# Performance work log

Hardware: AMD Instinct MI355X
Metric: run time of the kernel (lower is better)

The kernel has to match this reference:

```python
import jax, jax.numpy as jnp
from jax import lax
import numpy as np

D_MODEL = 1024
BATCH = 16
SEQ = 2048
DEPTH = 2
DEC_BATCH = 2
DEC_SEQ = 16384

GRID_W = 64
HEAD_DIM = 64
EPS = 1e-6
A_Q_HEADS = 8
A_KV_HEADS = 2
ROPE_THETA = 10000.0
Q_BLOCK = 128
B_PATTERNS = ((128, 1), (512, 4), (2048, 16))
B_BRANCHES = len(B_PATTERNS)
B_HEADS = 4
C_HEADS = 16
C_WIN_ROWS = 8
C_WIN_COLS = 16
C_COL_BLOCK = 16
C_SLAB = 32
X_HEADS = 4
X_HEAD_DIM = D_MODEL // X_HEADS
MEM_TOKENS = 256
D_FF = ((8 * D_MODEL + 3 * 256 - 1) // (3 * 256)) * 256
A_Q_W = A_Q_HEADS * HEAD_DIM
A_KV_W = A_KV_HEADS * HEAD_DIM
B_QKV_W = 3 * B_BRANCHES * B_HEADS * HEAD_DIM
IN_AB = A_Q_W + 2 * A_KV_W + B_QKV_W
OUT_AB = A_Q_W + B_HEADS * HEAD_DIM
IN_C = 3 * C_HEADS * HEAD_DIM
OUT_C = C_HEADS * HEAD_DIM


def _rms_norm(x, g):
    xf = x.astype(jnp.float32)
    y = xf * lax.rsqrt(jnp.mean(xf * xf, axis=-1, keepdims=True) + EPS)
    return (y * g.astype(jnp.float32)).astype(x.dtype)


def _alibi_slopes(n):
    return jnp.exp2(-8.0 * jnp.arange(1, n + 1, dtype=jnp.float32) / n)


def _axial_rope_tables(n_tok):
    t = jnp.arange(n_tok, dtype=jnp.int32)
    row = (t // GRID_W).astype(jnp.float32)
    col = (t % GRID_W).astype(jnp.float32)
    axis_dim = HEAD_DIM // 2
    inv_freq = ROPE_THETA ** (-jnp.arange(0, axis_dim, 2, dtype=jnp.float32) / axis_dim)
    ang = jnp.concatenate([row[:, None] * inv_freq, col[:, None] * inv_freq], axis=-1)
    return jnp.cos(ang), jnp.sin(ang)


def _apply_rope(x, cos, sin):
    x2 = x.reshape(*x.shape[:-1], HEAD_DIM // 2, 2)
    xr, xi = x2[..., 0], x2[..., 1]
    c = cos[None, :, None, :].astype(x.dtype)
    s = sin[None, :, None, :].astype(x.dtype)
    return jnp.stack([xr * c - xi * s, xr * s + xi * c], axis=-1).reshape(x.shape)


def _gqa_block_attention(q, k, v):
    bn, s_len = q.shape[:2]
    grp = A_Q_HEADS // A_KV_HEADS
    nb = s_len // Q_BLOCK
    qb = q.reshape(bn, nb, Q_BLOCK, A_KV_HEADS, grp, HEAD_DIM).transpose(1, 0, 2, 3, 4, 5)
    scale = HEAD_DIM ** -0.5

    def one_block(qi):
        s = jnp.einsum('bqkgd,bskd->bkgqs', qi, k, preferred_element_type=jnp.float32) * scale
        p = jax.nn.softmax(s, axis=-1).astype(v.dtype)
        return jnp.einsum('bkgqs,bskd->bqkgd', p, v)

    o = lax.map(one_block, qb)
    return o.transpose(1, 0, 2, 3, 4, 5).reshape(bn, s_len, A_Q_HEADS * HEAD_DIM)


def _dilated_branch(q, k, v, dil, half, slopes):
    bn, s_len, nh, dh = q.shape
    L = s_len // dil
    nb = -(-L // half)
    Lp = nb * half

    def to_strided(x):
        return x.reshape(bn, L, dil, nh, dh).transpose(0, 2, 1, 3, 4).reshape(bn * dil, L, nh, dh)

    qs, ks, vs = to_strided(q), to_strided(k), to_strided(v)
    qb = jnp.pad(qs, ((0, 0), (0, Lp - L), (0, 0), (0, 0))).reshape(bn * dil, nb, half, nh, dh)

    def bands(x):
        xp = jnp.pad(x, ((0, 0), (half, Lp - L + half), (0, 0), (0, 0)))
        return jnp.concatenate(
            [xp[:, o:o + Lp].reshape(bn * dil, nb, half, nh, dh) for o in (0, half, 2 * half)], axis=2)

    kb, vb = bands(ks), bands(vs)
    qi = np.arange(nb)[:, None, None] * half + np.arange(half)[None, :, None]
    kj = np.arange(nb)[:, None, None] * half + np.arange(3 * half)[None, None, :] - half
    rel = kj - qi
    valid = (np.abs(rel) <= half) & (kj >= 0) & (kj < L)
    dist = (np.abs(rel) * dil).astype(np.float32)
    s = jnp.einsum('znqhd,znkhd->znhqk', qb, kb, preferred_element_type=jnp.float32) * (dh ** -0.5)
    s = s - slopes[None, :, None, None] * dist[:, None]
    s = jnp.where(valid[:, None], s, -jnp.inf)
    lse = jax.nn.logsumexp(s, axis=-1, keepdims=True)
    p = jnp.exp(s - lse).astype(vb.dtype)
    o = jnp.einsum('znhqk,znkhd->znqhd', p, vb)
    lse = jnp.moveaxis(lse[..., 0], 2, 3)

    def from_strided(y):
        rest = y.shape[3:]
        y = y.reshape(bn, dil, Lp, *rest)[:, :, :L]
        return jnp.moveaxis(y, 1, 2).reshape(bn, s_len, *rest)

    return from_strided(o), from_strided(lse)


def _dilated_mixture(zb):
    bn, s_len = zb.shape[:2]
    slopes = _alibi_slopes(B_BRANCHES * B_HEADS).reshape(B_BRANCHES, B_HEADS)
    outs, lses = [], []
    for g, (window, dil) in enumerate(B_PATTERNS):
        o, lse = _dilated_branch(zb[:, :, 0, g], zb[:, :, 1, g], zb[:, :, 2, g],
                                 dil, window // (2 * dil), slopes[g])
        outs.append(o)
        lses.append(lse)
    wts = jax.nn.softmax(jnp.stack(lses), axis=0)
    out = jnp.sum(wts[..., None].astype(outs[0].dtype) * jnp.stack(outs), axis=0)
    return out.reshape(bn, s_len, B_HEADS * HEAD_DIM)


def _neighbourhood_attention(q, k, v, rpb):
    bn, s_len, nh, dh = q.shape
    rows = s_len // GRID_W
    kh = min(C_WIN_ROWS, rows)
    qg = q.reshape(bn, rows, GRID_W, nh, dh)
    kg = k.reshape(bn, rows, GRID_W, nh, dh)
    vg = v.reshape(bn, rows, GRID_W, nh, dh)
    n_cb = GRID_W // C_COL_BLOCK
    slab_start = np.clip(np.arange(n_cb) * C_COL_BLOCK - C_WIN_COLS // 2, 0, GRID_W - C_SLAB)
    qcol = np.arange(n_cb)[:, None] * C_COL_BLOCK + np.arange(C_COL_BLOCK)[None, :]
    cstart = np.clip(qcol - C_WIN_COLS // 2, 0, GRID_W - C_WIN_COLS)
    kcol = slab_start[:, None] + np.arange(C_SLAB)[None, :]
    col_valid = (kcol[:, None, :] >= cstart[:, :, None]) & (kcol[:, None, :] < cstart[:, :, None] + C_WIN_COLS)
    col_idx = np.clip(kcol[:, None, :] - qcol[:, :, None] + C_WIN_COLS - 1, 0, 2 * C_WIN_COLS - 2)
    col_bias = rpb[:, :, col_idx]
    scale = dh ** -0.5

    def row_fn(r):
        rs = jnp.clip(r - kh // 2, 0, rows - kh)
        kr = lax.dynamic_slice_in_dim(kg, rs, kh, axis=1)
        vr = lax.dynamic_slice_in_dim(vg, rs, kh, axis=1)
        ks = jnp.stack([kr[:, :, s0:s0 + C_SLAB] for s0 in slab_start], axis=2)
        vs = jnp.stack([vr[:, :, s0:s0 + C_SLAB] for s0 in slab_start], axis=2)
        qr = lax.dynamic_index_in_dim(qg, r, axis=1, keepdims=False).reshape(bn, n_cb, C_COL_BLOCK, nh, dh)
        s = jnp.einsum('bnqhd,binchd->bhnqic', qr, ks, preferred_element_type=jnp.float32) * scale
        ridx = rs + jnp.arange(kh) - r + (C_WIN_ROWS - 1)
        bias = jnp.take(col_bias, ridx, axis=1).transpose(0, 2, 3, 1, 4)
        s = s + bias[None].astype(jnp.float32)
        s = jnp.where(col_valid[:, :, None, :], s, -jnp.inf)
        shp = s.shape
        p = jax.nn.softmax(s.reshape(*shp[:-2], kh * C_SLAB), axis=-1).reshape(shp).astype(vs.dtype)
        o = jnp.einsum('bhnqic,binchd->bnqhd', p, vs)
        return o.reshape(bn, GRID_W, nh, dh)

    out = lax.map(row_fn, jnp.arange(rows, dtype=jnp.int32))
    return out.transpose(1, 0, 2, 3, 4).reshape(bn, s_len, nh * dh)


def _mixer_ab(h, w_in, g_qn, g_kn, w_out):
    bn, s_len, _ = h.shape
    z = h @ w_in
    qa, ka, va, zb = jnp.split(z, [A_Q_W, A_Q_W + A_KV_W, A_Q_W + 2 * A_KV_W], axis=-1)
    qa = _rms_norm(qa.reshape(bn, s_len, A_Q_HEADS, HEAD_DIM), g_qn)
    ka = _rms_norm(ka.reshape(bn, s_len, A_KV_HEADS, HEAD_DIM), g_kn)
    cos, sin = _axial_rope_tables(s_len)
    qa = _apply_rope(qa, cos, sin)
    ka = _apply_rope(ka, cos, sin)
    va = va.reshape(bn, s_len, A_KV_HEADS, HEAD_DIM)
    oa = _gqa_block_attention(qa, ka, va)
    ob = _dilated_mixture(zb.reshape(bn, s_len, 3, B_BRANCHES, B_HEADS, HEAD_DIM))
    return jnp.concatenate([oa, ob], axis=-1) @ w_out


def _mixer_c(h, w_in, rpb, w_out):
    bn, s_len, _ = h.shape
    z = (h @ w_in).reshape(bn, s_len, 3, C_HEADS, HEAD_DIM)
    return _neighbourhood_attention(z[:, :, 0], z[:, :, 1], z[:, :, 2], rpb) @ w_out


def _memory_cross_attention(h, mem, g_mem, wq, wkv, wo):
    bn, s_len, _ = h.shape
    n_mem = mem.shape[1]
    m = _rms_norm(mem, g_mem)
    q = (h @ wq).reshape(bn, s_len, X_HEADS, X_HEAD_DIM)
    kv = (m @ wkv).reshape(bn, n_mem, 2, X_HEADS, X_HEAD_DIM)
    s = jnp.einsum('bshd,bmhd->bhsm', q, kv[:, :, 0], preferred_element_type=jnp.float32) * (X_HEAD_DIM ** -0.5)
    p = jax.nn.softmax(s, axis=-1).astype(kv.dtype)
    o = jnp.einsum('bhsm,bmhd->bshd', p, kv[:, :, 1]).reshape(bn, s_len, D_MODEL)
    return o @ wo


def _swiglu(h, w_gu, w_down):
    g, u = jnp.split(h @ w_gu, 2, axis=-1)
    return (jax.nn.silu(g) * u) @ w_down


def _encoder_trunk(x, mem, g_mix, w_in_ab, g_qn, g_kn, w_out_ab, w_in_c, rpb_c, w_out_c,
                   g_xattn, g_mem, wq_x, wkv_x, wo_x, g_ffn, w_gu, w_down, g_final):
    for l in range(DEPTH):
        h = _rms_norm(x, g_mix[l])
        if l % 2 == 0:
            e = l // 2
            x = x + _mixer_ab(h, w_in_ab[e], g_qn[e], g_kn[e], w_out_ab[e])
        else:
            o = l // 2
            x = x + _mixer_c(h, w_in_c[o], rpb_c[o], w_out_c[o])
        x = x + _memory_cross_attention(_rms_norm(x, g_xattn[l]), mem, g_mem[l], wq_x[l], wkv_x[l], wo_x[l])
        x = x + _swiglu(_rms_norm(x, g_ffn[l]), w_gu[l], w_down[l])
    return _rms_norm(x, g_final)


def setup_inputs(seed: int = 0) -> dict:
    key = jax.random.key(seed)
    ks = jax.random.split(key, 24)
    f32 = jnp.float32
    n_even = (DEPTH + 1) // 2
    n_odd = DEPTH // 2

    def nrm(k, shape, scale):
        return jax.random.normal(k, shape, f32) * scale

    def gain(k, shape):
        return 1.0 + 0.05 * jax.random.normal(k, shape, f32)

    return {
        "x_prompt": nrm(ks[0], (BATCH, SEQ, D_MODEL), 1.0),
        "x_sample": nrm(ks[1], (DEC_BATCH, DEC_SEQ, D_MODEL), 1.0),
        "mem_prompt": nrm(ks[2], (BATCH, MEM_TOKENS, D_MODEL), 1.0),
        "mem_sample": nrm(ks[3], (DEC_BATCH, MEM_TOKENS, D_MODEL), 1.0),
        "g_mix": gain(ks[4], (DEPTH, D_MODEL)),
        "w_in_ab": nrm(ks[5], (n_even, D_MODEL, IN_AB), D_MODEL ** -0.5),
        "g_qn": gain(ks[6], (n_even, HEAD_DIM)),
        "g_kn": gain(ks[7], (n_even, HEAD_DIM)),
        "w_out_ab": nrm(ks[8], (n_even, OUT_AB, D_MODEL), OUT_AB ** -0.5),
        "w_in_c": nrm(ks[9], (n_odd, D_MODEL, IN_C), D_MODEL ** -0.5),
        "rpb_c": nrm(ks[10], (n_odd, C_HEADS, 2 * C_WIN_ROWS - 1, 2 * C_WIN_COLS - 1), 0.1),
        "w_out_c": nrm(ks[11], (n_odd, OUT_C, D_MODEL), OUT_C ** -0.5),
        "g_xattn": gain(ks[12], (DEPTH, D_MODEL)),
        "g_mem": gain(ks[13], (DEPTH, D_MODEL)),
        "wq_x": nrm(ks[14], (DEPTH, D_MODEL, D_MODEL), D_MODEL ** -0.5),
        "wkv_x": nrm(ks[15], (DEPTH, D_MODEL, 2 * D_MODEL), D_MODEL ** -0.5),
        "wo_x": nrm(ks[16], (DEPTH, D_MODEL, D_MODEL), D_MODEL ** -0.5),
# ... rest of the reference not shown
```

## Files before the change

kernel.hip:

```cpp
#include <hip/hip_runtime.h>
#include <hip/hip_cooperative_groups.h>
#include <cstdint>
#include <cstdio>
namespace cg = cooperative_groups;

#ifndef MULTI_LAUNCH
#define MULTI_LAUNCH 0
#endif

typedef unsigned short bf16_t;
typedef short bf16x8 __attribute__((ext_vector_type(8)));
typedef short s16x4 __attribute__((ext_vector_type(4)));
typedef short v4i16_t __attribute__((ext_vector_type(4)));
typedef float f32x4 __attribute__((ext_vector_type(4)));
typedef float f32x2_t __attribute__((ext_vector_type(2)));
typedef __bf16 bf16x2_t __attribute__((ext_vector_type(2)));
typedef unsigned u32x4 __attribute__((ext_vector_type(4)));
typedef unsigned u32x2 __attribute__((ext_vector_type(2)));

#define LOG2E 1.4426950408889634f
constexpr int NTOK = 65536;
constexpr int NPROMPT = 32768;
constexpr int ZW = 3072;
constexpr int DFF = 2816;
// ... 134 lines not shown
}

template <bool RS> struct EpiStore {
  bf16_t* C; int ldc;
  __device__ __forceinline__ void operator()(f32x4 (&acc)[4][8], int m0, int rl0, int cb, int l15, int quad, const float* sR) const {
#pragma unroll
    for (int m = 0; m < 4; ++m) {
      const int rl = rl0 + 16 * m + l15; const float rs = RS ? sR[rl] : 1.f;
      bf16_t* rp = C + (size_t)(m0 + rl) * ldc + cb + 4 * quad;
#pragma unroll
      for (int n = 0; n < 8; ++n) { const f32x4 v = acc[m][n] * rs; u32x2 w; w.x = cvtpk(v[0], v[1]); w.y = cvtpk(v[2], v[3]); *(u32x2*)(rp + 16 * n) = w; }
    }
  }
};
struct EpiInAB {
  bf16_t* Z; const float* gq; const float* gk; const float2* rope;
  __device__ __forceinline__ void operator()(f32x4 (&acc)[4][8], int m0, int rl0, int cb0, int l15, int quad, const float* sR) const {
#pragma unroll
    for (int hh = 0; hh < 2; ++hh) {
      const int cb = cb0 + 64 * hh;
      if (cb >= 640) {
#pragma unroll
        for (int m = 0; m < 4; ++m) {
          const int rl = rl0 + 16 * m + l15; const float rs = sR[rl];
          bf16_t* rp = Z + (size_t)(m0 + rl) * ZW + cb + 4 * quad;
#pragma unroll
          for (int n = 0; n < 4; ++n) { const f32x4 v = acc[m][4 * hh + n] * rs; u32x2 w; w.x = cvtpk(v[0], v[1]); w.y = cvtpk(v[2], v[3]); *(u32x2*)(rp + 16 * n) = w; }
        }
      } else {
        const float* g = cb < 512 ? gq : gk;
        f32x4 gv[4];
#pragma unroll
        for (int n = 0; n < 4; ++n) gv[n] = *(const f32x4*)(g + 16 * n + 4 * quad);
#pragma unroll
        for (int m = 0; m < 4; ++m) {
          const int rl = rl0 + 16 * m + l15; const int row = m0 + rl; const float rs = sR[rl];
          f32x4 z[4]; float s2 = 0.f;
#pragma unroll
          for (int n = 0; n < 4; ++n) { z[n] = acc[m][4 * hh + n] * rs; s2 += z[n][0] * z[n][0] + z[n][1] * z[n][1] + z[n][2] * z[n][2] + z[n][3] * z[n][3]; }
          s2 += __shfl_xor(s2, 16); s2 += __shfl_xor(s2, 32);
          const float r = rsqrtf(s2 * (1.0f / 64.0f) + EPS);
          const int pos = row < NPROMPT ? (row & 2047) : (row & 16383);
          const int gr = pos >> 6, gc = pos & 63;
          bf16_t* rp = Z + (size_t)row * ZW + cb + 4 * quad;
#pragma unroll
          for (int n = 0; n < 4; ++n) {
            const int ap = (n < 2) ? gr : gc;
            const f32x4 zn = z[n] * r * gv[n];
            float2 c0, c1; { const unsigned long long w0 = __hip_atomic_load((const unsigned long long*)(rope + ap * 16 + ((8 * n + 2 * quad) & 15)), __ATOMIC_RELAXED, __HIP_MEMORY_SCOPE_AGENT), w1 = __hip_atomic_load((const unsigned long long*)(rope + ap * 16 + ((8 * n + 2 * quad + 1) & 15)), __ATOMIC_RELAXED, __HIP_MEMORY_SCOPE_AGENT); c0.x = __uint_as_float((unsigned)w0); c0.y = __uint_as_float((unsigned)(w0 >> 32)); c1.x = __uint_as_float((unsigned)w1); c1.y = __uint_as_float((unsigned)(w1 >> 32)); }
            const float o0 = zn[0] * c0.x - zn[1] * c0.y, o1 = zn[0] * c0.y + zn[1] * c0.x;
            const float o2 = zn[2] * c1.x - zn[3] * c1.y, o3 = zn[2] * c1.y + zn[3] * c1.x;
            u32x2 w; w.x = cvtpk(o0, o1); w.y = cvtpk(o2, o3); *(u32x2*)(rp + 16 * n) = w;
          }
        }
      }
    }
  }
};
struct EpiResid {
  const float* src_tile; float* dst;
  __device__ __forceinline__ void operator()(f32x4 (&acc)[4][8], int m0, int rl0, int cb, int l15, int quad, const float* sR) const {
#pragma unroll
    for (int m = 0; m < 4; ++m) {
      const int rl = rl0 + 16 * m + l15;
      const float* sp = src_tile + (size_t)rl * 1024 + cb + 4 * quad; float* dp = dst + (size_t)(m0 + rl) * 1024 + cb + 4 * quad;
#pragma unroll
      for (int n = 0; n < 8; ++n) { const f32x4 x = ld_agent_f32x4(sp + 16 * n); *(f32x4*)(dp + 16 * n) = x + acc[m][n]; }
    }
  }
};
struct EpiSwiGLU {
  bf16_t* H;
  __device__ __forceinline__ void operator()(f32x4 (&acc)[4][8], int m0, int rl0, int cb, int l15, int quad, const float* sR) const {
    const int hc0 = (cb >> 8) * 128 + ((cb >> 7) & 1) * 64 + 4 * quad;
#pragma unroll
    for (int m = 0; m < 4; ++m) {
      const int rl = rl0 + 16 * m + l15; const float rs = sR[rl];
      bf16_t* rp = H + (size_t)(m0 + rl) * DFF + hc0;
#pragma unroll
      for (int pp = 0; pp < 4; ++pp) {
        const f32x4 g = acc[m][2 * pp] * rs, u = acc[m][2 * pp + 1] * rs; float h[4];
#pragma unroll
        for (int j = 0; j < 4; ++j) h[j] = g[j] / (1.0f + __expf(-g[j])) * u[j];
        u32x2 w; w.x = cvtpk(h[0], h[1]); w.y = cvtpk(h[2], h[3]); *(u32x2*)(rp + 16 * pp) = w;
      }
    }
  }
};

template <int DH, int KT, int NQT, bool PF, class Ctx>
__device__ __forceinline__ void attn_item(unsigned char* smem, const Ctx& c) {
  constexpr int LDK = DH + 8, CH = DH / 8, NCH = KT * CH / 256, NKS = DH / 32, NK4 = KT / 16, NKK = KT / 32, NDT = DH / 16;
  bf16_t* sK = (bf16_t*)smem; bf16_t* sV = sK + KT * LDK;
  const int tid = get_tid(), lane = tid & 63;
  const int wid = __builtin_amdgcn_readfirstlane(tid >> 6);
  const int l15 = lane & 15, quad = lane >> 4;
  bf16x8 qf[NQT][NKS];
#pragma unroll
  for (int qt = 0; qt < NQT; ++qt) {
    const bf16_t* qp = c.qptr(wid, qt * 16 + l15);
#pragma unroll
    for (int ks = 0; ks < NKS; ++ks) qf[qt][ks] = __builtin_bit_cast(bf16x8, ld_agent_u32x4(qp + ks * 32 + quad * 8));
  }
  f32x4 o[NQT][NDT];
  float mrow[NQT], lrow[NQT];
#pragma unroll
  for (int qt = 0; qt < NQT; ++qt) {
    mrow[qt] = -1e30f; lrow[qt] = 0.f;
#pragma unroll
    for (int dt = 0; dt < NDT; ++dt) o[qt][dt] = (f32x4){0.f, 0.f, 0.f, 0.f};
  }
  const int nt = c.ntiles();
  u32x4 rk[NCH], rv[NCH];
  if constexpr (PF) {
#pragma unroll
    for (int i = 0; i < NCH; ++i) {
      const int ci = tid + 256 * i, row = ci / CH, ch = ci % CH;
      ld16_sc1(rk[i], c.kptr(0, row) + ch * 8); ld16_sc1(rv[i], c.vptr(0, row) + ch * 8);
    }
  }
  for (int t = 0; t < nt; ++t) {
    __syncthreads();
    if constexpr (PF) {
      static_assert(!PF || NCH == 2, "wait list below is written for two chunks per matrix");
      asm volatile("s_waitcnt vmcnt(0)" : "+v"(rk[0]), "+v"(rk[NCH - 1]), "+v"(rv[0]), "+v"(rv[NCH - 1]) :: "memory");
#pragma unroll
      for (int i = 0; i < NCH; ++i) {
        const int ci = tid + 256 * i, row = ci / CH, ch = ci % CH;
        *(u32x4*)(sK + row * LDK + ch * 8) = rk[i]; *(u32x4*)(sV + row * LDK + ch * 8) = rv[i];
      }
    } else {
#pragma unroll
      for (int i = 0; i < NCH; ++i) {
        const int ci = tid + 256 * i, row = ci / CH, ch = ci % CH;
        *(u32x4*)(sK + row * LDK + ch * 8) = ld_agent_u32x4(c.kptr(t, row) + ch * 8);
      }
#pragma unroll
      for (int i = 0; i < NCH; ++i) {
        const int ci = tid + 256 * i, row = ci / CH, ch = ci % CH;
        *(u32x4*)(sV + row * LDK + ch * 8) = ld_agent_u32x4(c.vptr(t, row) + ch * 8);
      }
    }
    __syncthreads();
    if constexpr (PF) {
      if (t + 1 < nt) {
#pragma unroll
        for (int i = 0; i < NCH; ++i) {
          const int ci = tid + 256 * i, row = ci / CH, ch = ci % CH;
          ld16_sc1(rk[i], c.kptr(t + 1, row) + ch * 8); ld16_sc1(rv[i], c.vptr(t + 1, row) + ch * 8);
        }
      }
    }
    if (c.active(t, wid)) {
      f32x4 s[NQT][NK4];
#pragma unroll
      for (int qt = 0; qt < NQT; ++qt)
#pragma unroll
        for (int k4 = 0; k4 < NK4; ++k4) s[qt][k4] = (f32x4){0.f, 0.f, 0.f, 0.f};
#pragma unroll
      for (int k4 = 0; k4 < NK4; ++k4)
#pragma unroll
        for (int ks = 0; ks < NKS; ++ks) {
          const bf16x8 kf = *(const bf16x8*)(sK + (16 * k4 + l15) * LDK + ks * 32 + quad * 8);
#pragma unroll
          for (int qt = 0; qt < NQT; ++qt) s[qt][k4] = __builtin_amdgcn_mfma_f32_16x16x32_bf16(kf, qf[qt][ks], s[qt][k4], 0, 0, 0);
        }
#pragma unroll
      for (int qt = 0; qt < NQT; ++qt) {
        float mx = -1e30f;
#pragma unroll
        for (int k4 = 0; k4 < NK4; ++k4)
#pragma unroll
          for (int j = 0; j < 4; ++j) { const float v = c.score(t, wid, qt * 16 + l15, 16 * k4 + 4 * quad + j, s[qt][k4][j]); s[qt][k4][j] = v; mx = fmaxf(mx, v); }
        mx = fmaxf(mx, __shfl_xor(mx, 16)); mx = fmaxf(mx, __shfl_xor(mx, 32));
        const float mnew = fmaxf(mrow[qt], mx);
        const float alpha = __builtin_amdgcn_exp2f(mrow[qt] - mnew);
        mrow[qt] = mnew;
        float psum = 0.f;
#pragma unroll
        for (int k4 = 0; k4 < NK4; ++k4)
#pragma unroll
          for (int j = 0; j < 4; ++j) { const float pv = __builtin_amdgcn_exp2f(s[qt][k4][j] - mnew); s[qt][k4][j] = pv; psum += pv; }
        lrow[qt] = lrow[qt] * alpha + psum;
#pragma unroll
        for (int dt = 0; dt < NDT; ++dt) o[qt][dt] *= alpha;
      }
#pragma unroll
      for (int kk = 0; kk < NKK; ++kk) {
        bf16x8 pf[NQT];
#pragma unroll
        for (int qt = 0; qt < NQT; ++qt) {
          u32x4 w;
          w.x = cvtpk(s[qt][2 * kk][0], s[qt][2 * kk][1]); w.y = cvtpk(s[qt][2 * kk][2], s[qt][2 * kk][3]);
          w.z = cvtpk(s[qt][2 * kk + 1][0], s[qt][2 * kk + 1][1]); w.w = cvtpk(s[qt][2 * kk + 1][2], s[qt][2 * kk + 1][3]);
          pf[qt] = __builtin_bit_cast(bf16x8, w);
        }
        const bf16_t* vb = sV + (32 * kk + 4 * quad + (l15 >> 2)) * LDK + 4 * (l15 & 3);
#pragma unroll
        for (int dt = 0; dt < NDT; ++dt) {
          const s16x4 lo = tr_read(vb + 16 * dt);
          const s16x4 hi = tr_read(vb + 16 * LDK + 16 * dt);
          const bf16x8 vf = (bf16x8){lo[0], lo[1], lo[2], lo[3], hi[0], hi[1], hi[2], hi[3]};
#pragma unroll
          for (int qt = 0; qt < NQT; ++qt) o[qt][dt] = __builtin_amdgcn_mfma_f32_16x16x32_bf16(vf, pf[qt], o[qt][dt], 0, 0, 0);
        }
      }
    }
  }
#pragma unroll
  for (int qt = 0; qt < NQT; ++qt) {
    float l = lrow[qt];
    l += __shfl_xor(l, 16); l += __shfl_xor(l, 32);
    const float inv = 1.0f / l;
    bf16_t* op = c.optr(wid, qt * 16 + l15) + 4 * quad;
#pragma unroll
    for (int dt = 0; dt < NDT; ++dt) { const f32x4 v = o[qt][dt] * inv; u32x2 w; w.x = cvtpk(v[0], v[1]); w.y = cvtpk(v[2], v[3]); *(u32x2*)(op + 16 * dt) = w; }
    if (quad == 0) c.store_lse(wid, qt * 16 + l15, mrow[qt] + __builtin_amdgcn_logf(l));
  }
}

struct CtxA {
  bf16_t* qbase; const bf16_t* kbase; int nt;
  __device__ __forceinline__ const bf16_t* qptr(int w, int ql) const { return qbase + (size_t)(32 * w + ql) * ZW; }
  __device__ __forceinline__ bf16_t* optr(int w, int ql) const { return qbase + (size_t)(32 * w + ql) * ZW; }
  __device__ __forceinline__ const bf16_t* kptr(int t, int r) const { return kbase + (size_t)(64 * t + r) * ZW; }
  __device__ __forceinline__ const bf16_t* vptr(int t, int r) const { return kbase + (size_t)(64 * t + r) * ZW + 128; }
  __device__ __forceinline__ int ntiles() const { return nt; }
  __device__ __forceinline__ bool active(int, int) const { return true; }
  __device__ __forceinline__ float score(int, int, int, int, float s) const { return s * (0.125f * LOG2E); }
  __device__ __forceinline__ void store_lse(int, int, float) const {}
};
struct CtxB {
  bf16_t* zs; float* lse; int d, r, L, i0, qcol, kcol, vcol; float slope_l2;
  __device__ __forceinline__ const bf16_t* qptr(int w, int ql) const { return zs + (size_t)((i0 + 32 * w + ql) * d + r) * ZW + qcol; }
  __device__ __forceinline__ bf16_t* optr(int w, int ql) const { return zs + (size_t)((i0 + 32 * w + ql) * d + r) * ZW + qcol; }
  __device__ __forceinline__ int kidx(int t, int row) const { int i = i0 - 64 + 64 * t + row; i = i < 0 ? 0 : i; return i > L - 1 ? L - 1 : i; }
  __device__ __forceinline__ const bf16_t* kptr(int t, int row) const { return zs + (size_t)(kidx(t, row) * d + r) * ZW + kcol; }
  __device__ __forceinline__ const bf16_t* vptr(int t, int row) const { return zs + (size_t)(kidx(t, row) * d + r) * ZW + vcol; }
  __device__ __forceinline__ int ntiles() const { return 4; }
  __device__ __forceinline__ bool active(int t, int w) const { return w < 2 ? (t < 3) : (t >= 1); }
  __device__ __forceinline__ float score(int t, int w, int ql, int kl, float s) const {
    const int qi = i0 + 32 * w + ql, ki = i0 - 64 + 64 * t + kl; int rel = ki - qi; rel = rel < 0 ? -rel : rel;
    const bool valid = (rel <= 64) && (ki >= 0) && (ki < L);
    return valid ? s * (0.125f * LOG2E) - slope_l2 * (float)rel : -1e30f;
  }
  __device__ __forceinline__ void store_lse(int w, int ql, float v) const { lse[i0 + 32 * w + ql] = v; }
};
struct CtxC {
  bf16_t* zs; const float* rpb; int R, r0, rb, hc;
  __device__ __forceinline__ const bf16_t* qptr(int w, int ql) const { return zs + (size_t)((r0 + (w >> 1)) * 64 + 32 * (w & 1) + ql) * ZW + hc; }
  __device__ __forceinline__ bf16_t* optr(int w, int ql) const { return zs + (size_t)((r0 + (w >> 1)) * 64 + 32 * (w & 1) + ql) * ZW + hc; }
  __device__ __forceinline__ int krow(int t) const { const int kr = rb + t; return kr > R - 1 ? R - 1 : kr; }
  __device__ __forceinline__ const bf16_t* kptr(int t, int row) const { return zs + (size_t)(krow(t) * 64 + row) * ZW + 1024 + hc; }
  __device__ __forceinline__ const bf16_t* vptr(int t, int row) const { return zs + (size_t)(krow(t) * 64 + row) * ZW + 2048 + hc; }
  __device__ __forceinline__ int ntiles() const { return 9; }
  __device__ __forceinline__ int rstart(int r) const { int rs = r - 4; rs = rs < 0 ? 0 : rs; return rs > R - 8 ? R - 8 : rs; }
  __device__ __forceinline__ bool active(int t, int w) const { const int r = r0 + (w >> 1), rs = rstart(r), kr = rb + t; return kr >= rs && kr < rs + 8; }
  __device__ __forceinline__ float score(int t, int w, int ql, int kl, float s) const {
    const int r = r0 + (w >> 1), cq = 32 * (w & 1) + ql, kr = rb + t;
    int cs = cq - 8; cs = cs < 0 ? 0 : cs; cs = cs > 48 ? 48 : cs;
    const bool valid = (kl >= cs) && (kl < cs + 16);
    const int idx = valid ? (kr - r + 7) * 31 + (kl - cq + 15) : 0;
    const float b = rpb[idx];
    return valid ? (s * 0.125f + b) * LOG2E : -1e30f;
  }
  __device__ __forceinline__ void store_lse(int, int, float) const {}
};
struct CtxX {
  bf16_t* qbase; const bf16_t* kv;
  __device__ __forceinline__ const bf16_t* qptr(int w, int ql) const { return qbase + (size_t)(16 * w + ql) * 1024; }
  __device__ __forceinline__ bf16_t* optr(int w, int ql) const { return qbase + (size_t)(16 * w + ql) * 1024; }
  __device__ __forceinline__ const bf16_t* kptr(int t, int row) const { return kv + (size_t)(32 * t + row) * 2048; }
  __device__ __forceinline__ const bf16_t* vptr(int t, int row) const { return kv + (size_t)(32 * t + row) * 2048 + 1024; }
  __device__ __forceinline__ int ntiles() const { return 8; }
  __device__ __forceinline__ bool active(int, int) const { return true; }
  __device__ __forceinline__ float score(int, int, int, int, float s) const { return s * (0.0625f * LOG2E); }
  __device__ __forceinline__ void store_lse(int, int, float) const {}
};

__device__ __forceinline__ void wt_tile(unsigned char* smem, const float* src, int K, int N, const float* gain, bf16_t* dst, int perm, int t) {
  float* tl = (float*)smem;
  const int nkt = K >> 6; const int rt = t / nkt, kt = t - rt * nkt; const int R0 = rt * 64, k0 = kt * 64;
  const int tid = get_tid(); const int rr = tid & 63;
  const int R = R0 + rr; int sc = R;
  if (perm) { const int T = R >> 8, within = R & 255, wc = within >> 7, n = (within & 127) >> 4, i = within & 15; sc = (n & 1) * DFF + 128 * T + 64 * wc + 16 * (n >> 1) + i; }
  __syncthreads();
#pragma unroll 4
  for (int i = 0; i < 16; ++i) {
    const int kk = (tid >> 6) + 4 * i;
    float v = src[(size_t)(k0 + kk) * N + sc];
    if (gain) v *= gain[k0 + kk];
    tl[kk * 65 + rr] = v;
  }
  __syncthreads();
  const int r2 = tid >> 2, kq = tid & 3;
  u32x4 w0, w1;
  w0.x = cvtpk(tl[(16 * kq + 0) * 65 + r2], tl[(16 * kq + 1) * 65 + r2]); w0.y = cvtpk(tl[(16 * kq + 2) * 65 + r2], tl[(16 * kq + 3) * 65 + r2]);
  w0.z = cvtpk(tl[(16 * kq + 4) * 65 + r2], tl[(16 * kq + 5) * 65 + r2]); w0.w = cvtpk(tl[(16 * kq + 6) * 65 + r2], tl[(16 * kq + 7) * 65 + r2]);
  w1.x = cvtpk(tl[(16 * kq + 8) * 65 + r2], tl[(16 * kq + 9) * 65 + r2]); w1.y = cvtpk(tl[(16 * kq + 10) * 65 + r2], tl[(16 * kq + 11) * 65 + r2]);
  w1.z = cvtpk(tl[(16 * kq + 12) * 65 + r2], tl[(16 * kq + 13) * 65 + r2]); w1.w = cvtpk(tl[(16 * kq + 14) * 65 + r2], tl[(16 * kq + 15) * 65 + r2]);
  bf16_t* dp = dst + ((size_t)((k0 + 16 * kq) >> 5) * N + (R0 + r2)) * 32 + ((16 * kq) & 31);
  *(u32x4*)dp = w0; *(u32x4*)(dp + 8) = w1;
}
__device__ __forceinline__ void wt_matrix(unsigned char* smem, const float* src, int K, int N, const float* gain, bf16_t* dst, int perm) {
  const int ntile = (K >> 6) * (N >> 6);
  for (int t = blockIdx.x; t < ntile; t += gridDim.x) wt_tile(smem, src, K, N, gain, dst, perm, t);
}

__device__ __forceinline__ void tile_seq(int tt, int& seqbase, int& qb, int& S) {
  if (tt < 256) { seqbase = (tt >> 4) * 2048; qb = tt & 15; S = 2048; }
  else { const int u = tt - 256; seqbase = NPROMPT + (u >> 7) * 16384; qb = u & 127; S = 16384; }
}

typedef const __attribute__((address_space(4))) Params* KParams;
__device__ __forceinline__ void run_phase(int ph, KParams kp, unsigned char* smem) {
  unsigned char* ws = kp->ws;
  bf16_t* Z = (bf16_t*)(ws + WS_Z);
  const int tid = get_tid();
  const int L = ph >= 10 ? 1 : 0;
  switch (ph) {
    case 0: {
      wt_matrix(smem, kp->w_in_ab, 1024, 3072, kp->g_mix, (bf16_t*)(ws + WS_WT_IN_AB), 0);
      wt_matrix(smem, kp->w_out_ab, 768, 1024, nullptr, (bf16_t*)(ws + WS_WT_OUT_AB), 0);
      wt_matrix(smem, kp->w_in_c, 1024, 3072, kp->g_mix + 1024, (bf16_t*)(ws + WS_WT_IN_C), 0);
      wt_matrix(smem, kp->w_out_c, 1024, 1024, nullptr, (bf16_t*)(ws + WS_WT_OUT_C), 0);
      for (int l = 0; l < 2; ++l) {
        wt_matrix(smem, kp->wq_x + (size_t)l * 1024 * 1024, 1024, 1024, kp->g_xattn + l * 1024, (bf16_t*)(ws + WS_WT_Q) + (size_t)l * 1024 * 1024, 0);
        wt_matrix(smem, kp->wkv_x + (size_t)l * 1024 * 2048, 1024, 2048, kp->g_mem + l * 1024, (bf16_t*)(ws + WS_WT_KV) + (size_t)l * 2048 * 1024, 0);
        wt_matrix(smem, kp->wo_x + (size_t)l * 1024 * 1024, 1024, 1024, nullptr, (bf16_t*)(ws + WS_WT_O) + (size_t)l * 1024 * 1024, 0);
        wt_matrix(smem, kp->w_gu + (size_t)l * 1024 * 5632, 1024, 5632, kp->g_ffn + l * 1024, (bf16_t*)(ws + WS_WT_GU) + (size_t)l * 5632 * 1024, 1);
        wt_matrix(smem, kp->w_down + (size_t)l * DFF * 1024, DFF, 1024, nullptr, (bf16_t*)(ws + WS_WT_DOWN) + (size_t)l * 1024 * DFF, 0);
      }
      const int gi = blockIdx.x * 256 + tid;
      if (gi < 4096) {
        const int pos = gi >> 4, f = gi & 15;
        const float inv_freq = exp2f(-(float)f * 0.83048202372184058696f);
        const float ang = (float)pos * inv_freq;
        float2 cs; cs.x = cosf(ang); cs.y = sinf(ang);
        ((float2*)(ws + WS_ROPE))[gi] = cs;
      }
    } break;
    case 1: {
      const int n_ab = 512 * 12, n_kv = 36 * 8;
      for (int t = blockIdx.x; t < n_ab + 2 * n_kv; t += gridDim.x) {
        if (t < n_ab) {
          int mt, nt; tile_map(t, 12, gridDim.x, mt, nt);
          EpiInAB e{Z, kp->g_qn, kp->g_kn, (const float2*)(ws + WS_ROPE)};
          gemm_tile<true>(smem, xin_row(kp->x_prompt, kp->x_sample, mt * 128), 1024, (const bf16_t*)(ws + WS_WT_IN_AB), 3072, 1024, e, mt * 128, nt * 256);
        } else {
          int u = t - n_ab; const int l = u / n_kv; u -= l * n_kv; const int mt = u >> 3, nt = u & 7;
          EpiStore<true> e{(bf16_t*)(ws + WS_KVMEM) + (size_t)l * 4608 * 2048, 2048};
          gemm_tile<true>(smem, mem_row(kp->mem_prompt, kp->mem_sample, mt * 128), 1024, (const bf16_t*)(ws + WS_WT_KV) + (size_t)l * 2048 * 1024, 2048, 1024, e, mt * 128, nt * 256);
        }
      }
    } break;
    case 2: {
      for (int it = blockIdx.x; it < 4096 + 6144; it += gridDim.x) {
        if (it < 4096) {
          int seqbase, qi, h, nt;
          if (gridDim.x == 512) {
            const int bid = blockIdx.x, i = it >> 9, xcd = bid & 7, l = (bid >> 3) + 64 * (i & 3);
            if (it < 2048) { const int g = xcd >> 1, id = l * 2 + (xcd & 1); qi = id >> 2; h = (g & 1) * 4 + (id & 3); seqbase = NPROMPT + (g >> 1) * 16384; nt = 256; }
            else { const int grp = xcd + 8 * (l >> 6), id = l & 63; qi = id >> 2; h = (grp & 1) * 4 + (id & 3); seqbase = (grp >> 1) * 2048; nt = 32; }
          } else if (it < 2048) { const int s = it >> 10, rem = it & 1023; qi = rem >> 3; h = rem & 7; seqbase = NPROMPT + s * 16384; nt = 256; }
          else { const int a = it - 2048; const int s = a >> 7, rem = a & 127; qi = rem >> 3; h = rem & 7; seqbase = s * 2048; nt = 32; }
          CtxA c{Z + (size_t)(seqbase + 128 * qi) * ZW + h * 64, Z + (size_t)seqbase * ZW + 512 + (h >> 2) * 64, nt};
          attn_item<64, 64, 2, true>(smem, c);
        } else {
          const int b = it - 4096; const int h = b & 3, g = (b >> 2) % 3, tt = b / 12;
          int seqbase, qb, S; tile_seq(tt, seqbase, qb, S);
          const int d = g == 0 ? 1 : (g == 1 ? 4 : 16);
          const int Ls = S / d, nb = Ls >> 7; const int r = qb / nb, mblk = qb - r * nb;
          const float slope = exp2f(-8.0f * (float)(4 * g + h + 1) / 12.0f);
          CtxB c{Z + (size_t)seqbase * ZW, (float*)(ws + WS_LSE) + (size_t)(g * 4 + h) * NTOK + seqbase + r * Ls, d, r, Ls, mblk * 128,
                 768 + ((0 * 3 + g) * 4 + h) * 64, 768 + ((1 * 3 + g) * 4 + h) * 64, 768 + ((2 * 3 + g) * 4 + h) * 64, slope * (float)d * LOG2E};
          attn_item<64, 64, 2, true>(smem, c);
        }
      }
    } break;
    case 3: {
      const float* lse = (const float*)(ws + WS_LSE);
      for (int i = blockIdx.x * 256 + tid; i < NTOK * 32; i += gridDim.x * 256) {
        const int T = i >> 5, h = (i >> 3) & 3, c8 = i & 7;
        int sb, pos, lg;
        if (T < NPROMPT) { sb = T & ~2047; pos = T & 2047; lg = 11; } else { sb = NPROMPT + ((T - NPROMPT) & ~16383); pos = (T - NPROMPT) & 16383; lg = 14; }
        const float l0 = ld_agent_f32(lse + (size_t)(0 * 4 + h) * NTOK + sb + pos);
        const float l1 = ld_agent_f32(lse + (size_t)(1 * 4 + h) * NTOK + sb + ((pos & 3) << (lg - 2)) + (pos >> 2));
        const float l2 = ld_agent_f32(lse + (size_t)(2 * 4 + h) * NTOK + sb + ((pos & 15) << (lg - 4)) + (pos >> 4));
        const float mx = fmaxf(l0, fmaxf(l1, l2));
        float w0 = __builtin_amdgcn_exp2f(l0 - mx), w1 = __builtin_amdgcn_exp2f(l1 - mx), w2 = __builtin_amdgcn_exp2f(l2 - mx);
        const float inv = 1.0f / (w0 + w1 + w2); w0 *= inv; w1 *= inv; w2 *= inv;
        const bf16_t* zr = Z + (size_t)T * ZW;
        const u32x4 a = ld_agent_u32x4(zr + 768 + (0 * 4 + h) * 64 + c8 * 8), b = ld_agent_u32x4(zr + 768 + (1 * 4 + h) * 64 + c8 * 8), cc = ld_agent_u32x4(zr + 768 + (2 * 4 + h) * 64 + c8 * 8);
        u32x4 o;
#pragma unroll
        for (int k = 0; k < 4; ++k) {
          const float lo = w0 * bf2f((unsigned short)(a[k] & 0xffff)) + w1 * bf2f((unsigned short)(b[k] & 0xffff)) + w2 * bf2f((unsigned short)(cc[k] & 0xffff));
          const float hi = w0 * bf2f((unsigned short)(a[k] >> 16)) + w1 * bf2f((unsigned short)(b[k] >> 16)) + w2 * bf2f((unsigned short)(cc[k] >> 16));
          o[k] = cvtpk(lo, hi);
        }
        *(u32x4*)(Z + (size_t)T * ZW + 512 + h * 64 + c8 * 8) = o;
      }
    } break;
    case 4: case 7: case 9: case 12: case 15: case 17: {
      const bf16_t* A; int lda, K; const bf16_t* Bt;
      if (ph == 4) { A = Z; lda = ZW; K = 768; Bt = (const bf16_t*)(ws + WS_WT_OUT_AB); }
      else if (ph == 12) { A = Z; lda = ZW; K = 1024; Bt = (const bf16_t*)(ws + WS_WT_OUT_C); }
      else if (ph == 7 || ph == 15) { A = Z; lda = 1024; K = 1024; Bt = (const bf16_t*)(ws + WS_WT_O) + (size_t)L * 1024 * 1024; }
      else { A = Z; lda = DFF; K = DFF; Bt = (const bf16_t*)(ws + WS_WT_DOWN) + (size_t)L * 1024 * DFF; }
      for (int t = blockIdx.x; t < 512 * 4; t += gridDim.x) {
        int mt, nt; tile_map(t, 4, gridDim.x, mt, nt);
        EpiResid e{ph == 4 ? xin_row(kp->x_prompt, kp->x_sample, mt * 128) : kp->out + (size_t)mt * 128 * 1024, kp->out};
        gemm_tile<false>(smem, A + (size_t)mt * 128 * lda, lda, Bt, 1024, K, e, mt * 128, nt * 256);
      }
    } break;
    case 5: case 10: case 13: {
      const bf16_t* Bt; int NT, ldc;
      if (ph == 10) { Bt = (const bf16_t*)(ws + WS_WT_IN_C); NT = 12; ldc = ZW; }
      else { Bt = (const bf16_t*)(ws + WS_WT_Q) + (size_t)L * 1024 * 1024; NT = 4; ldc = 1024; }
      for (int t = blockIdx.x; t < 512 * NT; t += gridDim.x) {
        int mt, nt; tile_map(t, NT, gridDim.x, mt, nt);
        EpiStore<true> e{Z, ldc};
        gemm_tile<true>(smem, kp->out + (size_t)mt * 128 * 1024, 1024, Bt, NT * 256, 1024, e, mt * 128, nt * 256);
      }
    } break;
    case 6: case 14: {
      const bf16_t* kvm = (const bf16_t*)(ws + WS_KVMEM) + (size_t)L * 4608 * 2048;
      for (int it = blockIdx.x; it < 4096; it += gridDim.x) {
        int idx = it; if (gridDim.x == 512) idx = (blockIdx.x & 7) * 512 + (blockIdx.x >> 3) + 64 * (it >> 9);
        const int h = idx & 3, tile = idx >> 2, T0 = tile * 64;
        const int bidx = T0 < NPROMPT ? (T0 >> 11) : 16 + ((T0 - NPROMPT) >> 14);
        CtxX c{Z + (size_t)T0 * 1024 + h * 256, kvm + (size_t)bidx * 256 * 2048 + h * 256};
        attn_item<256, 32, 1, false>(smem, c);
      }
    } break;
    case 8: case 16: {
      const bf16_t* Bt = (const bf16_t*)(ws + WS_WT_GU) + (size_t)L * 5632 * 1024;
      for (int t = blockIdx.x; t < 512 * 22; t += gridDim.x) {
        int mt, nt; tile_map(t, 22, gridDim.x, mt, nt);
        EpiSwiGLU e{Z};
        gemm_tile<true>(smem, kp->out + (size_t)mt * 128 * 1024, 1024, Bt, 5632, 1024, e, mt * 128, nt * 256);
      }
    } break;
    case 11: {
      float* srpb = (float*)(smem + 2 * 64 * 72 * 2);
      for (int it = blockIdx.x; it < 8192; it += gridDim.x) {
        int h = it & 15, tt = it >> 4;
        if (gridDim.x == 512) { const int l = (blockIdx.x >> 3) + 64 * (it >> 9); h = 2 * (blockIdx.x & 7) + (l & 1); tt = l >> 1; }
        int seqbase, rp, S; tile_seq(tt, seqbase, rp, S);
        const int R = S >> 6, r0 = 2 * rp;
        int rb = r0 - 4; rb = rb < 0 ? 0 : rb; rb = rb > R - 8 ? R - 8 : rb;
        __syncthreads();
        for (int i = tid; i < 15 * 31; i += 256) srpb[i] = kp->rpb_c[h * 15 * 31 + i];
        CtxC c{Z + (size_t)seqbase * ZW, srpb, R, r0, rb, h * 64};
        attn_item<64, 64, 2, true>(smem, c);
      }
    } break;
    case 18: {
      const int lane = tid & 63, wv = blockIdx.x * 4 + (tid >> 6), nwv = gridDim.x * 4;
      for (int row = wv; row < NTOK; row += nwv) {
        float* xr = kp->out + (size_t)row * 1024;
        f32x4 v[4]; float s = 0.f;
#pragma unroll
        for (int i = 0; i < 4; ++i) { v[i] = ld_agent_f32x4(xr + i * 256 + lane * 4); s += v[i][0] * v[i][0] + v[i][1] * v[i][1] + v[i][2] * v[i][2] + v[i][3] * v[i][3]; }
        s += __shfl_xor(s, 1); s += __shfl_xor(s, 2); s += __shfl_xor(s, 4); s += __shfl_xor(s, 8); s += __shfl_xor(s, 16); s += __shfl_xor(s, 32);
        const float r = rsqrtf(s * (1.0f / 1024.0f) + EPS);
#pragma unroll
        for (int i = 0; i < 4; ++i) { const f32x4 g = *(const f32x4*)(kp->g_final + i * 256 + lane * 4); *(f32x4*)(xr + i * 256 + lane * 4) = v[i] * r * g; }
      }
    } break;
    default: break;
  }
}

constexpr int NPHASE = 19;

template <bool COOP>
__global__ void __launch_bounds__(256, 2) mega(Params p) {
  __shared__ __attribute__((aligned(16))) unsigned char smem[SMEM_BYTES];
  if constexpr (COOP) {
    cg::grid_group grid = cg::this_grid();
#define STEP(PH) { KParams kp = (KParams)__builtin_amdgcn_kernarg_segment_ptr(); asm volatile("" : "+s"(kp)); run_phase(PH, kp, smem); if (PH + 1 < NPHASE) grid.sync(); }
    STEP(0) STEP(1) STEP(2) STEP(3) STEP(4) STEP(5) STEP(6) STEP(7) STEP(8) STEP(9)
    STEP(10) STEP(11) STEP(12) STEP(13) STEP(14) STEP(15) STEP(16) STEP(17) STEP(18)
#undef STEP
  } else {
    for (int ph = p.phase_lo; ph < p.phase_hi; ++ph) {
      KParams kp = (KParams)__builtin_amdgcn_kernarg_segment_ptr();
      asm volatile("" : "+s"(kp));
      run_phase(ph, kp, smem);
    }
  }
}

extern "C" void kernel_launch(void* const* d_in, const int* in_sizes, int n_in, void* d_out, int out_size, void* d_ws, size_t ws_size, hipStream_t stream) {
  static int grid = 0;
  if (grid == 0) {
    if (n_in != 21 || ws_size < WS_END) { fprintf(stderr, "kernel_launch: n_in %d ws %zu (need %zu)\n", n_in, ws_size, (size_t)WS_END); grid = -1; return; }
    int dev = 0, cus = 0, per_cu = 0;
    hipGetDevice(&dev);
    hipDeviceGetAttribute(&cus, hipDeviceAttributeMultiprocessorCount, dev);
#if MULTI_LAUNCH
    hipOccupancyMaxActiveBlocksPerMultiprocessor(&per_cu, (const void*)mega<false>, 256, 0);
#else
    hipOccupancyMaxActiveBlocksPerMultiprocessor(&per_cu, (const void*)mega<true>, 256, 0);
#endif
    if (per_cu < 1) per_cu = 1;
    if (per_cu > 2) per_cu = 2;
    grid = cus * per_cu;
  }
  if (grid < 0) return;
  Params p{};
  p.x_prompt = (const float*)d_in[0]; p.x_sample = (const float*)d_in[1]; p.mem_prompt = (const float*)d_in[2]; p.mem_sample = (const float*)d_in[3];
  p.g_mix = (const float*)d_in[4]; p.w_in_ab = (const float*)d_in[5]; p.g_qn = (const float*)d_in[6]; p.g_kn = (const float*)d_in[7]; p.w_out_ab = (const float*)d_in[8];
  p.w_in_c = (const float*)d_in[9]; p.rpb_c = (const float*)d_in[10]; p.w_out_c = (const float*)d_in[11]; p.g_xattn = (const float*)d_in[12]; p.g_mem = (const float*)d_in[13];
  p.wq_x = (const float*)d_in[14]; p.wkv_x = (const float*)d_in[15]; p.wo_x = (const float*)d_in[16]; p.g_ffn = (const float*)d_in[17]; p.w_gu = (const float*)d_in[18]; p.w_down = (const float*)d_in[19];
  p.g_final = (const float*)d_in[20];
  p.out = (float*)d_out; p.ws = (unsigned char*)d_ws;
#if MULTI_LAUNCH
  for (int ph = 0; ph < NPHASE; ++ph) {
    p.phase_lo = ph; p.phase_hi = ph + 1;
    hipLaunchKernelGGL(mega<false>, dim3(grid), dim3(256), 0, stream, p);
// ... 19 lines not shown
```

Baseline: 10.91 ms.

## Double query rows per warp in GQA attention items and process score tiles in pairs

Attention A items now handle 256 query rows instead of 128, with each warp owning 64 rows (NQT=4). Each K/V tile loaded into shared memory is therefore reused across twice as many queries, and the number of A work items is halved. To keep register pressure bounded, QK scores and softmax are computed two query tiles at a time, and the probabilities are packed into bf16 fragments before the PV MFMA loop. The risks are higher register use, which can lower occupancy or cause spills, and fewer work items, which worsens load balance across the grid.

```diff
diff --git a/kernel.hip b/kernel.hip
--- a/kernel.hip
+++ b/kernel.hip
@@ -310,49 +310,54 @@
       }
     }
     if (c.active(t, wid)) {
-      f32x4 s[NQT][NK4];
-#pragma unroll
-      for (int qt = 0; qt < NQT; ++qt)
-#pragma unroll
-        for (int k4 = 0; k4 < NK4; ++k4) s[qt][k4] = (f32x4){0.f, 0.f, 0.f, 0.f};
-#pragma unroll
-      for (int k4 = 0; k4 < NK4; ++k4)
-#pragma unroll
-        for (int ks = 0; ks < NKS; ++ks) {
-          const bf16x8 kf = *(const bf16x8*)(sK + (16 * k4 + l15) * LDK + ks * 32 + quad * 8);
-#pragma unroll
-          for (int qt = 0; qt < NQT; ++qt) s[qt][k4] = __builtin_amdgcn_mfma_f32_16x16x32_bf16(kf, qf[qt][ks], s[qt][k4], 0, 0, 0);
+      constexpr int QG = NQT < 2 ? NQT : 2;
+      bf16x8 pfa[NQT][NKK];
+#pragma unroll
+      for (int g = 0; g < NQT; g += QG) {
+        f32x4 s[QG][NK4];
+#pragma unroll
+        for (int q = 0; q < QG; ++q)
+#pragma unroll
+          for (int k4 = 0; k4 < NK4; ++k4) s[q][k4] = (f32x4){0.f, 0.f, 0.f, 0.f};
+#pragma unroll
+        for (int k4 = 0; k4 < NK4; ++k4)
+#pragma unroll
+          for (int ks = 0; ks < NKS; ++ks) {
+            const bf16x8 kf = *(const bf16x8*)(sK + (16 * k4 + l15) * LDK + ks * 32 + quad * 8);
+#pragma unroll
+            for (int q = 0; q < QG; ++q) s[q][k4] = __builtin_amdgcn_mfma_f32_16x16x32_bf16(kf, qf[g + q][ks], s[q][k4], 0, 0, 0);
+          }
+#pragma unroll
+        for (int q = 0; q < QG; ++q) {
+          const int qt = g + q;
+          float mx = -1e30f;
+#pragma unroll
+          for (int k4 = 0; k4 < NK4; ++k4)
+#pragma unroll
+            for (int j = 0; j < 4; ++j) { const float v = c.score(t, wid, qt * 16 + l15, 16 * k4 + 4 * quad + j, s[q][k4][j]); s[q][k4][j] = v; mx = fmaxf(mx, v); }
+          mx = fmaxf(mx, __shfl_xor(mx, 16)); mx = fmaxf(mx, __shfl_xor(mx, 32));
+          const float mnew = fmaxf(mrow[qt], mx);
+          const float alpha = __builtin_amdgcn_exp2f(mrow[qt] - mnew);
+          mrow[qt] = mnew;
+          float psum = 0.f;
+#pragma unroll
+          for (int k4 = 0; k4 < NK4; ++k4)
+#pragma unroll
+            for (int j = 0; j < 4; ++j) { const float pv = __builtin_amdgcn_exp2f(s[q][k4][j] - mnew); s[q][k4][j] = pv; psum += pv; }
+          lrow[qt] = lrow[qt] * alpha + psum;
+#pragma unroll
+          for (int dt = 0; dt < NDT; ++dt) o[qt][dt] *= alpha;
+#pragma unroll
+          for (int kk = 0; kk < NKK; ++kk) {
+            u32x4 w;
+            w.x = cvtpk(s[q][2 * kk][0], s[q][2 * kk][1]); w.y = cvtpk(s[q][2 * kk][2], s[q][2 * kk][3]);
+            w.z = cvtpk(s[q][2 * kk + 1][0], s[q][2 * kk + 1][1]); w.w = cvtpk(s[q][2 * kk + 1][2], s[q][2 * kk + 1][3]);
+            pfa[qt][kk] = __builtin_bit_cast(bf16x8, w);
+          }
         }
-#pragma unroll
-      for (int qt = 0; qt < NQT; ++qt) {
-        float mx = -1e30f;
-#pragma unroll
-        for (int k4 = 0; k4 < NK4; ++k4)
-#pragma unroll
-          for (int j = 0; j < 4; ++j) { const float v = c.score(t, wid, qt * 16 + l15, 16 * k4 + 4 * quad + j, s[qt][k4][j]); s[qt][k4][j] = v; mx = fmaxf(mx, v); }
-        mx = fmaxf(mx, __shfl_xor(mx, 16)); mx = fmaxf(mx, __shfl_xor(mx, 32));
-        const float mnew = fmaxf(mrow[qt], mx);
-        const float alpha = __builtin_amdgcn_exp2f(mrow[qt] - mnew);
-        mrow[qt] = mnew;
-        float psum = 0.f;
-#pragma unroll
-        for (int k4 = 0; k4 < NK4; ++k4)
-#pragma unroll
-          for (int j = 0; j < 4; ++j) { const float pv = __builtin_amdgcn_exp2f(s[qt][k4][j] - mnew); s[qt][k4][j] = pv; psum += pv; }
-        lrow[qt] = lrow[qt] * alpha + psum;
-#pragma unroll
-        for (int dt = 0; dt < NDT; ++dt) o[qt][dt] *= alpha;
       }
 #pragma unroll
       for (int kk = 0; kk < NKK; ++kk) {
-        bf16x8 pf[NQT];
-#pragma unroll
-        for (int qt = 0; qt < NQT; ++qt) {
-          u32x4 w;
-          w.x = cvtpk(s[qt][2 * kk][0], s[qt][2 * kk][1]); w.y = cvtpk(s[qt][2 * kk][2], s[qt][2 * kk][3]);
-          w.z = cvtpk(s[qt][2 * kk + 1][0], s[qt][2 * kk + 1][1]); w.w = cvtpk(s[qt][2 * kk + 1][2], s[qt][2 * kk + 1][3]);
-          pf[qt] = __builtin_bit_cast(bf16x8, w);
-        }
         const bf16_t* vb = sV + (32 * kk + 4 * quad + (l15 >> 2)) * LDK + 4 * (l15 & 3);
 #pragma unroll
         for (int dt = 0; dt < NDT; ++dt) {
@@ -360,7 +365,7 @@
           const s16x4 hi = tr_read(vb + 16 * LDK + 16 * dt);
           const bf16x8 vf = (bf16x8){lo[0], lo[1], lo[2], lo[3], hi[0], hi[1], hi[2], hi[3]};
 #pragma unroll
-          for (int qt = 0; qt < NQT; ++qt) o[qt][dt] = __builtin_amdgcn_mfma_f32_16x16x32_bf16(vf, pf[qt], o[qt][dt], 0, 0, 0);
+          for (int qt = 0; qt < NQT; ++qt) o[qt][dt] = __builtin_amdgcn_mfma_f32_16x16x32_bf16(vf, pfa[qt][kk], o[qt][dt], 0, 0, 0);
         }
       }
     }
@@ -379,8 +384,8 @@
 
 struct CtxA {
   bf16_t* qbase; const bf16_t* kbase; int nt;
-  __device__ __forceinline__ const bf16_t* qptr(int w, int ql) const { return qbase + (size_t)(32 * w + ql) * ZW; }
-  __device__ __forceinline__ bf16_t* optr(int w, int ql) const { return qbase + (size_t)(32 * w + ql) * ZW; }
+  __device__ __forceinline__ const bf16_t* qptr(int w, int ql) const { return qbase + (size_t)(64 * w + ql) * ZW; }
+  __device__ __forceinline__ bf16_t* optr(int w, int ql) const { return qbase + (size_t)(64 * w + ql) * ZW; }
   __device__ __forceinline__ const bf16_t* kptr(int t, int r) const { return kbase + (size_t)(64 * t + r) * ZW; }
   __device__ __forceinline__ const bf16_t* vptr(int t, int r) const { return kbase + (size_t)(64 * t + r) * ZW + 128; }
   __device__ __forceinline__ int ntiles() const { return nt; }
@@ -513,19 +518,19 @@
       }
     } break;
     case 2: {
-      for (int it = blockIdx.x; it < 4096 + 6144; it += gridDim.x) {
-        if (it < 4096) {
+      for (int it = blockIdx.x; it < 2048 + 6144; it += gridDim.x) {
+        if (it < 2048) {
           int seqbase, qi, h, nt;
           if (gridDim.x == 512) {
-            const int bid = blockIdx.x, i = it >> 9, xcd = bid & 7, l = (bid >> 3) + 64 * (i & 3);
-            if (it < 2048) { const int g = xcd >> 1, id = l * 2 + (xcd & 1); qi = id >> 2; h = (g & 1) * 4 + (id & 3); seqbase = NPROMPT + (g >> 1) * 16384; nt = 256; }
-            else { const int grp = xcd + 8 * (l >> 6), id = l & 63; qi = id >> 2; h = (grp & 1) * 4 + (id & 3); seqbase = (grp >> 1) * 2048; nt = 32; }
-          } else if (it < 2048) { const int s = it >> 10, rem = it & 1023; qi = rem >> 3; h = rem & 7; seqbase = NPROMPT + s * 16384; nt = 256; }
-          else { const int a = it - 2048; const int s = a >> 7, rem = a & 127; qi = rem >> 3; h = rem & 7; seqbase = s * 2048; nt = 32; }
-          CtxA c{Z + (size_t)(seqbase + 128 * qi) * ZW + h * 64, Z + (size_t)seqbase * ZW + 512 + (h >> 2) * 64, nt};
-          attn_item<64, 64, 2, true>(smem, c);
+            const int bid = blockIdx.x, i = it >> 9, xcd = bid & 7, l = (bid >> 3) + 64 * (i & 1);
+            if (it < 1024) { const int g = xcd >> 1, id = l * 2 + (xcd & 1); qi = id >> 2; h = (g & 1) * 4 + (id & 3); seqbase = NPROMPT + (g >> 1) * 16384; nt = 256; }
+            else { const int grp = xcd + 8 * (l >> 5), id = l & 31; qi = id >> 2; h = (grp & 1) * 4 + (id & 3); seqbase = (grp >> 1) * 2048; nt = 32; }
+          } else if (it < 1024) { const int s = it >> 9, rem = it & 511; qi = rem >> 3; h = rem & 7; seqbase = NPROMPT + s * 16384; nt = 256; }
+          else { const int a = it - 1024; const int s = a >> 6, rem = a & 63; qi = rem >> 3; h = rem & 7; seqbase = s * 2048; nt = 32; }
+          CtxA c{Z + (size_t)(seqbase + 256 * qi) * ZW + h * 64, Z + (size_t)seqbase * ZW + 512 + (h >> 2) * 64, nt};
+          attn_item<64, 64, 4, true>(smem, c);
         } else {
-          const int b = it - 4096; const int h = b & 3, g = (b >> 2) % 3, tt = b / 12;
+          const int b = it - 2048; const int h = b & 3, g = (b >> 2) % 3, tt = b / 12;
           int seqbase, qb, S; tile_seq(tt, seqbase, qb, S);
           const int d = g == 0 ? 1 : (g == 1 ? 4 : 16);
           const int Ls = S / d, nb = Ls >> 7; const int r = qb / nb, mblk = qb - r * nb;
```

After: 10.54 ms. 3.4% less time.
